# Optimization experiments

Hardware: AMD Instinct MI355X
Metric: run time of the kernel (lower is better)

## Reference

```python
"""Bidirectional hybrid encoder trunk: interleaved token mixers plus a squared-ReLU channel mixer.

Layer i uses token mixer (i mod 2): 0 = bidirectional RWKV-7 time mixing, 1 = chunked gMLP spatial gating.
Every layer: x += Mixer(RMSNorm(x)); x += SqReLU-MLP(RMSNorm(x)). One final RMSNorm at the end.
Input  x: (BATCH, SEQ, D_MODEL) float32.  Output: (BATCH, SEQ, D_MODEL).
"""
import jax, jax.numpy as jnp
from jax import lax

D_MODEL = 1024
BATCH = 2
SEQ = 8192
DEPTH = 2

N_MIXERS = 2
HEAD_DIM = 64
N_HEADS = D_MODEL // HEAD_DIM
DECAY_LORA = 64
ICLR_LORA = 64
GATE_LORA = 128
GN_EPS = 64e-5
N_DIR = 2
CHUNK = 128
GMLP_WIDTH = 2 * D_MODEL
GMLP_GROUP = 128
GMLP_GROUPS = GMLP_WIDTH // GMLP_GROUP
FFN_HIDDEN = 4 * D_MODEL
NORM_EPS = 1e-5
N_RWKV = (DEPTH + 1) // 2
N_GMLP = DEPTH // 2


def rms_norm(x, g):
    xf = x.astype(jnp.float32)
    y = xf * lax.rsqrt(jnp.mean(xf * xf, axis=-1, keepdims=True) + NORM_EPS)
    return (y * g.astype(jnp.float32)).astype(x.dtype)


def layer_norm(x, g, b):
    xf = x.astype(jnp.float32)
    mu = jnp.mean(xf, axis=-1, keepdims=True)
    xc = xf - mu
    var = jnp.mean(xc * xc, axis=-1, keepdims=True)
    y = xc * lax.rsqrt(var + NORM_EPS) * g.astype(jnp.float32) + b.astype(jnp.float32)
    return y.astype(x.dtype)


def centred_shift(x):
    x_prev = jnp.pad(x[:, :-1], ((0, 0), (1, 0), (0, 0)))
    x_next = jnp.pad(x[:, 1:], ((0, 0), (0, 1), (0, 0)))
    return 0.5 * (x_prev + x_next) - x


def wkv7_scan(r, w, k, v, a_vec, b_vec, reverse):
    """RWKV-7 generalised delta rule, all inputs (B, T, H, N) float32.
    S_t = S_{t-1} diag(w_t) + (S_{t-1} a_t) b_t^T + v_t k_t^T ;  o_t = S_t r_t.
    reverse=True runs the scan from the last position to the first."""
    B, T, H, N = r.shape
    xs = tuple(jnp.moveaxis(t, 1, 0) for t in (r, w, k, v, a_vec, b_vec))

    def step(S, inp):
        r_t, w_t, k_t, v_t, a_t, b_t = inp
        sa = jnp.einsum('bhvk,bhk->bhv', S, a_t)
        S = S * w_t[:, :, None, :] + sa[..., None] * b_t[:, :, None, :] + v_t[..., None] * k_t[:, :, None, :]
        o = jnp.einsum('bhvk,bhk->bhv', S, r_t)
        return S, o

    S0 = jnp.zeros((B, H, N, N), jnp.float32)
    _, o = lax.scan(step, S0, xs, reverse=reverse)
    return jnp.moveaxis(o, 0, 1)


def rwkv7_bidir(xn, mu, wr, wk, wv, wo, w0, w1, w2, a0, a1, a2, g1, g2, k_k, k_a, r_k, ln_g, ln_b):
    """Bidirectional RWKV-7 time mixing. xn: (B, T, D). Direction-specific decay (w*) and ICLR (a*) LoRAs."""
    B, T, D = xn.shape
    heads = lambda t: t.reshape(B, T, N_HEADS, HEAD_DIM)
    xx = centred_shift(xn)
    xr, xw, xk, xv, xa, xg = (xn + xx * mu[i] for i in range(6))
    r = heads(xr @ wr).astype(jnp.float32)
    k = heads(xk @ wk).astype(jnp.float32)
    v = heads(xv @ wv).astype(jnp.float32)
    g = jax.nn.sigmoid(xg @ g1) @ g2
    kk = k * k_k.reshape(N_HEADS, HEAD_DIM).astype(jnp.float32)
    kk = kk / jnp.maximum(jnp.sqrt(jnp.sum(kk * kk, axis=-1, keepdims=True)), 1e-12)
    k_a_h = k_a.reshape(N_HEADS, HEAD_DIM).astype(jnp.float32)
    r_k_f = r_k.astype(jnp.float32)
    scan_sum = jnp.zeros_like(r)
    bonus_sum = jnp.zeros_like(r)
    for d in range(N_DIR):
        w_log = -jax.nn.softplus(-(w0[d] + jnp.tanh(xw @ w1[d]) @ w2[d]).astype(jnp.float32)) - 0.5
        decay = heads(jnp.exp(-jnp.exp(w_log)))
        a = heads(jax.nn.sigmoid((a0[d] + (xa @ a1[d]) @ a2[d]).astype(jnp.float32)))
        k_d = k * (1.0 + (a - 1.0) * k_a_h)
        scan_sum = scan_sum + wkv7_scan(r, decay, k_d, v, -kk, kk * a, reverse=(d == 1))
        bonus_sum = bonus_sum + jnp.sum(r * k_d * r_k_f, axis=-1, keepdims=True) * v
    mu_h = jnp.mean(scan_sum, axis=-1, keepdims=True)
    oc = scan_sum - mu_h
    o = oc * lax.rsqrt(jnp.mean(oc * oc, axis=-1, keepdims=True) + GN_EPS)
    o = o.reshape(B, T, D) * ln_g.astype(jnp.float32) + ln_b.astype(jnp.float32)
    o = o + bonus_sum.reshape(B, T, D)
    return (o.astype(xn.dtype) * g) @ wo


def chunked_gmlp(xn, w_in, ln_g, ln_b, w_s, b_s, w_out):
    """Chunked spatial gating unit. xn: (B, T, D); w_s: (G, CHUNK, CHUNK) full (bidirectional); b_s: (G, CHUNK)."""
    B, T, D = xn.shape
    h = jax.nn.gelu(xn @ w_in, approximate=False)
    u, v = jnp.split(h, 2, axis=-1)
    v = layer_norm(v, ln_g, ln_b)
    v = v.reshape(B, T // CHUNK, CHUNK, GMLP_GROUPS, GMLP_GROUP)
    v = jnp.einsum('gij,bcjgd->bcigd', w_s, v) + jnp.transpose(b_s)[None, None, :, :, None]
    v = v.reshape(B, T, GMLP_WIDTH)
    return (u * v) @ w_out


def sqrelu_ffn(xn, w1, w2):
    h = jax.nn.relu(xn @ w1)
    return (h * h) @ w2


def setup_inputs(seed: int = 0) -> dict:
    key = jax.random.key(seed)
    ks = iter(jax.random.split(key, 40))
    nrm = lambda shape, scale: jax.random.normal(next(ks), shape, jnp.float32) * scale
    D, NR, NG = D_MODEL, N_RWKV, N_GMLP
    return {
        "x": nrm((BATCH, SEQ, D), 1.0),
        "mix_norm": 1.0 + nrm((DEPTH, D), 0.02),
        "ffn_norm": 1.0 + nrm((DEPTH, D), 0.02),
        "final_norm": 1.0 + nrm((D,), 0.02),
        "rwkv_mu": jax.random.uniform(next(ks), (NR, 6, D), jnp.float32),
        "rwkv_wr": nrm((NR, D, D), D ** -0.5),
        "rwkv_wk": nrm((NR, D, D), D ** -0.5),
        "rwkv_wv": nrm((NR, D, D), D ** -0.5),
        "rwkv_wo": nrm((NR, D, D), D ** -0.5),
        "rwkv_w0": jax.random.uniform(next(ks), (NR, N_DIR, D), jnp.float32, -6.0, 1.0),
        "rwkv_w1": nrm((NR, N_DIR, D, DECAY_LORA), D ** -0.5),
        "rwkv_w2": nrm((NR, N_DIR, DECAY_LORA, D), 0.1 * DECAY_LORA ** -0.5),
        "rwkv_a0": nrm((NR, N_DIR, D), 0.1),
        "rwkv_a1": nrm((NR, N_DIR, D, ICLR_LORA), D ** -0.5),
        "rwkv_a2": nrm((NR, N_DIR, ICLR_LORA, D), 0.1 * ICLR_LORA ** -0.5),
        "rwkv_g1": nrm((NR, D, GATE_LORA), D ** -0.5),
        "rwkv_g2": nrm((NR, GATE_LORA, D), GATE_LORA ** -0.5),
        "rwkv_k_k": 0.85 + nrm((NR, D), 0.02),
        "rwkv_k_a": 1.0 + nrm((NR, D), 0.02),
        "rwkv_r_k": nrm((NR, N_HEADS, HEAD_DIM), 0.1),
        "rwkv_ln_g": 1.0 + nrm((NR, D), 0.02),
        "rwkv_ln_b": nrm((NR, D), 0.02),
        "gmlp_w_in": nrm((NG, D, 2 * GMLP_WIDTH), D ** -0.5),
        "gmlp_ln_g": 1.0 + nrm((NG, GMLP_WIDTH), 0.02),
        "gmlp_ln_b": nrm((NG, GMLP_WIDTH), 0.02),
        "gmlp_w_s": nrm((NG, GMLP_GROUPS, CHUNK, CHUNK), CHUNK ** -0.5),
        "gmlp_b_s": 1.0 + nrm((NG, GMLP_GROUPS, CHUNK), 0.1),
        "gmlp_w_out": nrm((NG, GMLP_WIDTH, D), GMLP_WIDTH ** -0.5),
        "ffn_w1": nrm((DEPTH, D, FFN_HIDDEN), D ** -0.5),
        "ffn_w2": nrm((DEPTH, FFN_HIDDEN, D), FFN_HIDDEN ** -0.5),
    }


def reference(x, mix_norm, ffn_norm, final_norm, rwkv_mu, rwkv_wr, rwkv_wk, rwkv_wv, rwkv_wo,
              rwkv_w0, rwkv_w1, rwkv_w2, rwkv_a0, rwkv_a1, rwkv_a2, rwkv_g1, rwkv_g2,
              rwkv_k_k, rwkv_k_a, rwkv_r_k, rwkv_ln_g, rwkv_ln_b,
              gmlp_w_in, gmlp_ln_g, gmlp_ln_b, gmlp_w_s, gmlp_b_s, gmlp_w_out,
              ffn_w1, ffn_w2):
    for i in range(DEPTH):
        xn = rms_norm(x, mix_norm[i])
        j = i // N_MIXERS
        if i % N_MIXERS == 0:
            h = rwkv7_bidir(xn, rwkv_mu[j], rwkv_wr[j], rwkv_wk[j], rwkv_wv[j], rwkv_wo[j],
                            rwkv_w0[j], rwkv_w1[j], rwkv_w2[j], rwkv_a0[j], rwkv_a1[j], rwkv_a2[j],
                            rwkv_g1[j], rwkv_g2[j], rwkv_k_k[j], rwkv_k_a[j], rwkv_r_k[j],
                            rwkv_ln_g[j], rwkv_ln_b[j])
        else:
            h = chunked_gmlp(xn, gmlp_w_in[j], gmlp_ln_g[j], gmlp_ln_b[j], gmlp_w_s[j],
                             gmlp_b_s[j], gmlp_w_out[j])
        x = x + h
        x = x + sqrelu_ffn(rms_norm(x, ffn_norm[i]), ffn_w1[i], ffn_w2[i])
    return rms_norm(x, final_norm)
```

## Files before the change

kernel.hip:

```cpp
#include <hip/hip_runtime.h>
#include <hip/hip_cooperative_groups.h>
#include <cstdio>
#include <cstdint>
namespace cg = cooperative_groups;

#ifndef MK_SINGLE
#define MK_SINGLE 1
#endif

#define LAS __attribute__((address_space(3)))
typedef unsigned short bf16_t;
typedef short bf16x8 __attribute__((ext_vector_type(8)));
typedef float f32x4 __attribute__((ext_vector_type(4)));
typedef float f32x2 __attribute__((ext_vector_type(2)));
typedef unsigned u32x4 __attribute__((ext_vector_type(4)));
typedef unsigned u32x2 __attribute__((ext_vector_type(2)));

constexpr int BATCH = 2, T = 8192, D = 1024, FF = 4096, M = BATCH * T;
constexpr int NWAVES = 8, NTHR = 512;
constexpr float NORM_EPS = 1e-5f, GN_EPS = 64e-5f;

constexpr size_t MiB = 1u << 20;
constexpr size_t WS_SS = 0;
constexpr size_t WS_BAR = 1 * MiB + 65536;
// ... 209 lines not shown
template <bool BASE_F32> struct EpiRes {
    const float* basef; bf16_t* xb; float* ss;
    __device__ __forceinline__ void operator()(EPI_ARGS) const {
        const int col0 = u.pn * BM + wc * 32 + 8 * fq;
#pragma unroll
        EPI_ROWS { const int row = u.pm * BM + ai * HALF + wr * 64 + m * 16 + fr; const size_t off = (size_t)row * D + col0; float sq = 0.f;
#pragma unroll
            for (int bj = 0; bj < 2; ++bj) { f32x4 b0, b1;
                if (BASE_F32) { const float* bp = basef + off + bj * HALF; b0 = *(const f32x4*)bp; b1 = *(const f32x4*)(bp + 4); }
                else { const u32x4 w = *(const u32x4*)(xb + off + bj * HALF); float t[8]; unpack8(w, t); b0 = (f32x4){t[0], t[1], t[2], t[3]}; b1 = (f32x4){t[4], t[5], t[6], t[7]}; }
                const f32x4 v0 = acc[ai][bj][m][0] + b0, v1 = acc[ai][bj][m][1] + b1;
                *(u32x4*)(xb + off + bj * HALF) = pack8(v0, v1);
                sq += (v0[0] * v0[0] + v0[1] * v0[1]) + (v0[2] * v0[2] + v0[3] * v0[3]) + (v1[0] * v1[0] + v1[1] * v1[1]) + (v1[2] * v1[2] + v1[3] * v1[3]); }
            sq += __shfl_xor(sq, 16); sq += __shfl_xor(sq, 32);
            if (fq == 0) ss[(size_t)row * 16 + u.pn * 4 + wc] = sq; if (m & 1) asm volatile("" ::: "memory"); }
    }
};
struct EpiSq {
    bf16_t* H; const LAS float* RS;
    __device__ __forceinline__ void operator()(EPI_ARGS) const {
        const int col0 = u.pn * BM + wc * 32 + 8 * fq;
#pragma unroll
        EPI_ROWS { const int rl = ai * HALF + wr * 64 + m * 16 + fr; const float rs = RS[ui * 256 + rl]; bf16_t* rowp = H + (size_t)(u.pm * BM + rl) * FF + col0;
#pragma unroll
            for (int bj = 0; bj < 2; ++bj) { f32x4 v0 = acc[ai][bj][m][0] * rs, v1 = acc[ai][bj][m][1] * rs;
                for (int e = 0; e < 4; ++e) { const float a = fmaxf(v0[e], 0.f), b = fmaxf(v1[e], 0.f); v0[e] = a * a; v1[e] = b * b; }
                *(u32x4*)(rowp + bj * HALF) = pack8(v0, v1); } }
    }
};
struct EpiGelu {
    bf16_t* H; const LAS float* RS; f32x2* LNP;
    __device__ __forceinline__ void operator()(EPI_ARGS) const {
        const int col0 = u.pn * BM + wc * 32 + 8 * fq;
#pragma unroll
        EPI_ROWS { const int rl = ai * HALF + wr * 64 + m * 16 + fr; const float rs = RS[ui * 256 + rl]; const int row = u.pm * BM + rl; bf16_t* rowp = H + (size_t)row * FF + col0; float s = 0.f, q = 0.f;
#pragma unroll
            for (int bj = 0; bj < 2; ++bj) { f32x4 v0 = acc[ai][bj][m][0] * rs, v1 = acc[ai][bj][m][1] * rs;
                const f32x2 g0 = gelu_pk((f32x2){v0[0], v0[1]}), g1 = gelu_pk((f32x2){v0[2], v0[3]}), g2 = gelu_pk((f32x2){v1[0], v1[1]}), g3 = gelu_pk((f32x2){v1[2], v1[3]});
                v0 = (f32x4){g0.x, g0.y, g1.x, g1.y}; v1 = (f32x4){g2.x, g2.y, g3.x, g3.y};
                s += (v0[0] + v0[1]) + (v0[2] + v0[3]) + (v1[0] + v1[1]) + (v1[2] + v1[3]);
                q += (v0[0] * v0[0] + v0[1] * v0[1]) + (v0[2] * v0[2] + v0[3] * v0[3]) + (v1[0] * v1[0] + v1[1] * v1[1]) + (v1[2] * v1[2] + v1[3] * v1[3]);
                *(u32x4*)(rowp + bj * HALF) = pack8(v0, v1); }
            if (u.pn >= 8) { s += __shfl_xor(s, 16); s += __shfl_xor(s, 32); q += __shfl_xor(q, 16); q += __shfl_xor(q, 32);
                if (fq == 0) LNP[(size_t)row * 32 + (u.pn - 8) * 4 + wc] = (f32x2){s, q}; } }
    }
};
}

struct Args { const float* in[30]; float* out; unsigned char* ws; int ph_lo, ph_hi; };
struct Frame {
    LAS unsigned char* lds;
    int tid, lane, wave, G;
    float* out; unsigned char* ws;
};
#define LDS_WAIT() asm volatile("s_waitcnt lgkmcnt(0)" ::: "memory")

__device__ __forceinline__ void tr_item(const float* W, int ldw, bf16_t* WT, int ldt, int drow0, int dcol0, const float* ks, LAS float* scr, int k0, int n0, int lane) {
#pragma unroll 8
    for (int i = 0; i < 32; ++i) { const int kk = 2 * i + (lane >> 5); float v = W[(size_t)(k0 + kk) * ldw + n0 + (lane & 31)]; if (ks) v *= ks[k0 + kk]; scr[kk * 33 + (lane & 31)] = v; }
    LDS_WAIT(); asm volatile("" ::: "memory");
    const int c = lane & 7;
#pragma unroll
    for (int j = 0; j < 4; ++j) { const int n = (lane >> 3) + 8 * j; const LAS float* s = scr + (8 * c) * 33 + n;
        u32x4 o; o.x = cvt_pk_bf16(s[0 * 33], s[1 * 33]); o.y = cvt_pk_bf16(s[2 * 33], s[3 * 33]); o.z = cvt_pk_bf16(s[4 * 33], s[5 * 33]); o.w = cvt_pk_bf16(s[6 * 33], s[7 * 33]);
        *(u32x4*)(WT + (size_t)(drow0 + n0 + n) * ldt + dcol0 + k0 + 8 * c) = o; }
    LDS_WAIT(); asm volatile("" ::: "memory");
}
__device__ __forceinline__ void zero_item(bf16_t* WT, int ldt, int row0, int col0, int lane) {
#pragma unroll
    for (int j = 0; j < 4; ++j) { const int q = lane + 64 * j, r = q >> 3, c = q & 7; *(u32x4*)(WT + (size_t)(row0 + r) * ldt + col0 + 8 * c) = (u32x4){0u, 0u, 0u, 0u}; }
}
#define TR_MAT(W, KK, NN, WT, LDT, DR, DC, KS) { const int _n = ((KK) / 64) * ((NN) / 32); if (r < _n) { const int _nb = (NN) / 32; tr_item(W, NN, WT, LDT, DR, DC, KS, scr, 64 * (r / _nb), 32 * (r % _nb), F.lane); continue; } r -= _n; }

__device__ __forceinline__ void p0_phase(Frame& F, const Args& A) {
    LAS float* scr = (LAS float*)(F.lds + F.wave * 16384);
    const int gw = blockIdx.x * NWAVES + F.wave, NGW = F.G * NWAVES;
    bf16_t* WRKV = (bf16_t*)(F.ws + WS_WRKV); bf16_t* WO = (bf16_t*)(F.ws + WS_WO); bf16_t* L1 = (bf16_t*)(F.ws + WS_L1); bf16_t* L2 = (bf16_t*)(F.ws + WS_L2); bf16_t* G2 = (bf16_t*)(F.ws + WS_G2);
    const float* mu = A.in[4];
    constexpr int NZ1 = 128, NZ2 = 128;
    constexpr int NTOT = 4 * 512 + 2 * (4 * 32 + 64) + 4 * 32 + 64 + NZ1 + NZ2;
    for (int it = gw; it < NTOT; it += NGW) {
        int r = it;
        TR_MAT(A.in[5], 1024, 1024, WRKV, 1024, 0, 0, nullptr)
        TR_MAT(A.in[6], 1024, 1024, WRKV, 1024, 1024, 0, nullptr)
        TR_MAT(A.in[7], 1024, 1024, WRKV, 1024, 2048, 0, nullptr)
        TR_MAT(A.in[8], 1024, 1024, WO, 1024, 0, 0, nullptr)
        TR_MAT(A.in[10], 1024, 64, L1, 2048, 0, 0, nullptr)
        TR_MAT(A.in[10] + 1024 * 64, 1024, 64, L1, 2048, 64, 0, nullptr)
        TR_MAT(A.in[13], 1024, 64, L1, 2048, 128, 0, nullptr)
        TR_MAT(A.in[13] + 1024 * 64, 1024, 64, L1, 2048, 192, 0, nullptr)
        TR_MAT(A.in[15], 1024, 128, L1, 2048, 256, 0, nullptr)
        TR_MAT(A.in[10], 1024, 64, L1, 2048, 0, 1024, mu + 1 * D)
        TR_MAT(A.in[10] + 1024 * 64, 1024, 64, L1, 2048, 64, 1024, mu + 1 * D)
        TR_MAT(A.in[13], 1024, 64, L1, 2048, 128, 1024, mu + 4 * D)
        TR_MAT(A.in[13] + 1024 * 64, 1024, 64, L1, 2048, 192, 1024, mu + 4 * D)
        TR_MAT(A.in[15], 1024, 128, L1, 2048, 256, 1024, mu + 5 * D)
        TR_MAT(A.in[11], 64, 1024, L2, 128, 0, 0, nullptr)
        TR_MAT(A.in[11] + 64 * 1024, 64, 1024, L2, 128, 1024, 64, nullptr)
        TR_MAT(A.in[14], 64, 1024, L2, 128, 2048, 0, nullptr)
        TR_MAT(A.in[14] + 64 * 1024, 64, 1024, L2, 128, 3072, 64, nullptr)
        TR_MAT(A.in[16], 128, 1024, G2, 128, 0, 0, nullptr)
        if (r < NZ1) { zero_item(L1, 2048, 384 + 32 * (r / 32), 64 * (r % 32), F.lane); continue; } r -= NZ1;
        { const int grp = r / 32; zero_item(L2, 128, 32 * r, 64 * (1 - (grp & 1)), F.lane); }
    }
    const float* x = A.in[0]; const float* gn = A.in[1];
    bf16_t* XNXX = (bf16_t*)F.out; bf16_t* XR = (bf16_t*)(F.ws + WS_XR);
    f32x4 gv[4], m0[4], m2[4], m3[4];
#pragma unroll
    for (int j = 0; j < 4; ++j) { gv[j] = ((const f32x4*)gn)[64 * j + F.lane]; m0[j] = ((const f32x4*)mu)[64 * j + F.lane]; m2[j] = ((const f32x4*)(mu + 2 * D))[64 * j + F.lane]; m3[j] = ((const f32x4*)(mu + 3 * D))[64 * j + F.lane]; }
    for (int m = gw; m < M; m += NGW) {
        const int t = m & (T - 1); const bool hp = t > 0, hn = t < T - 1;
        const f32x4* xc = (const f32x4*)(x + (size_t)m * D) + F.lane; const f32x4* xp = xc - D / 4; const f32x4* xq = xc + D / 4;
        f32x4 vc[4], vp[4], vn[4]; float sc = 0.f, sp = 0.f, sn = 0.f; const f32x4 z4 = {0.f, 0.f, 0.f, 0.f};
#pragma unroll
        for (int j = 0; j < 4; ++j) { vc[j] = xc[64 * j]; vp[j] = hp ? xp[64 * j] : z4; vn[j] = hn ? xq[64 * j] : z4;
            sc += (vc[j].x * vc[j].x + vc[j].y * vc[j].y) + (vc[j].z * vc[j].z + vc[j].w * vc[j].w);
            sp += (vp[j].x * vp[j].x + vp[j].y * vp[j].y) + (vp[j].z * vp[j].z + vp[j].w * vp[j].w);
            sn += (vn[j].x * vn[j].x + vn[j].y * vn[j].y) + (vn[j].z * vn[j].z + vn[j].w * vn[j].w); }
        const float rc = 1.0f / sqrtf(wave_sum(sc) * (1.f / D) + NORM_EPS), rp = 1.0f / sqrtf(wave_sum(sp) * (1.f / D) + NORM_EPS), rn = 1.0f / sqrtf(wave_sum(sn) * (1.f / D) + NORM_EPS);
#pragma unroll
        for (int j = 0; j < 4; ++j) { const int col = 4 * (64 * j + F.lane);
            const f32x4 a = vc[j] * rc * gv[j], xx = (vp[j] * rp + vn[j] * rn) * gv[j] * 0.5f - a;
            const f32x4 vr = a + xx * m0[j], vk = a + xx * m2[j], vv = a + xx * m3[j];
            *(u32x2*)(XNXX + (size_t)m * 2048 + col) = (u32x2){cvt_pk_bf16(a[0], a[1]), cvt_pk_bf16(a[2], a[3])};
            *(u32x2*)(XNXX + (size_t)m * 2048 + 1024 + col) = (u32x2){cvt_pk_bf16(xx[0], xx[1]), cvt_pk_bf16(xx[2], xx[3])};
            *(u32x2*)(XR + (size_t)m * D + col) = (u32x2){cvt_pk_bf16(vr[0], vr[1]), cvt_pk_bf16(vr[2], vr[3])};
            *(u32x2*)(XR + (size_t)M * D + (size_t)m * D + col) = (u32x2){cvt_pk_bf16(vk[0], vk[1]), cvt_pk_bf16(vk[2], vk[3])};
            *(u32x2*)(XR + 2 * (size_t)M * D + (size_t)m * D + col) = (u32x2){cvt_pk_bf16(vv[0], vv[1]), cvt_pk_bf16(vv[2], vv[3])}; }
    }
}

__device__ __forceinline__ void convB_phase(Frame& F, const Args& A) {
    LAS float* scr = (LAS float*)(F.lds + F.wave * 16384);
    const int gw = blockIdx.x * NWAVES + F.wave, NGW = F.G * NWAVES;
    bf16_t* W1_0 = (bf16_t*)(F.ws + WS_W1_0); bf16_t* W2_0 = (bf16_t*)(F.ws + WS_W2_0); bf16_t* WIN = (bf16_t*)(F.ws + WS_WIN); bf16_t* WOUT = (bf16_t*)(F.ws + WS_WOUT);
    bf16_t* WSB = (bf16_t*)(F.ws + WS_WSB); bf16_t* W1_1 = (bf16_t*)(F.ws + WS_W1_1); bf16_t* W2_1 = (bf16_t*)(F.ws + WS_W2_1);
    constexpr int NTOT = 5 * 2048 + 1024 + 512;
    for (int it = gw; it < NTOT; it += NGW) {
        int r = it;
        TR_MAT(A.in[28], 1024, 4096, W1_0, 1024, 0, 0, A.in[2])
        TR_MAT(A.in[29], 4096, 1024, W2_0, 4096, 0, 0, nullptr)
        TR_MAT(A.in[22], 1024, 4096, WIN, 1024, 0, 0, A.in[1] + D)
        TR_MAT(A.in[28] + (size_t)D * FF, 1024, 4096, W1_1, 1024, 0, 0, A.in[2] + D)
        TR_MAT(A.in[29] + (size_t)D * FF, 4096, 1024, W2_1, 4096, 0, 0, nullptr)
        TR_MAT(A.in[27], 2048, 1024, WOUT, 2048, 0, 0, nullptr)
        { const float* s = A.in[25] + (size_t)r * 512 + F.lane * 8; const f32x4 a = *(const f32x4*)s, b = *(const f32x4*)(s + 4); *(u32x4*)(WSB + (size_t)r * 512 + F.lane * 8) = pack8(a, b); }
    }
}

constexpr int TC = 16, NCH = T / TC, SREC = 336;
template <int VAR>
__device__ __forceinline__ void scan_phase(Frame& F, const Args& A) {
    LAS float* BUF = (LAS float*)(F.lds);
    LAS float* OP = (LAS float*)(F.lds + 2 * TC * SREC * 4);
    const int tid = F.tid, lane = F.lane, wave = F.wave;
    const bool prod = wave >= 4; const int ptid = tid - 256;
    const bf16_t* Rg = (const bf16_t*)(F.ws + WS_R); const bf16_t* Kg = (const bf16_t*)(F.ws + WS_K); const bf16_t* Vg = (const bf16_t*)(F.ws + WS_V);
    const bf16_t* EWg = (const bf16_t*)F.out; const bf16_t* AAg = (const bf16_t*)(F.ws + WS_AA); bf16_t* ODg = (bf16_t*)(F.ws + WS_OD);
    for (int it0 = blockIdx.x; it0 < 256; it0 += F.G) {
        const int item = (F.G == 256) ? ((it0 & 7) * 32 + (it0 >> 3)) : it0;
        const int chain = item >> 2, quarter = item & 3, dir = chain & 1, bh = chain >> 1, b = bh >> 4, h = bh & 15, row0 = quarter * 16;
        const size_t boff = (size_t)b * T * D + h * 64;
        const bf16_t* Rp = Rg + boff; const bf16_t* Kp = Kg + boff; const bf16_t* Vp = Vg + boff;
        const bf16_t* Ep = EWg + (size_t)dir * M * D + boff; const bf16_t* Ap = AAg + (size_t)dir * M * D + boff; bf16_t* Op = ODg + (size_t)dir * M * D + boff + row0;
        const int pw = wave - 4, tq = lane >> 4, c4 = (lane & 15) * 4;
        u32x2 raw[4][5];
#pragma unroll
        for (int j = 0; j < 4; ++j) for (int q = 0; q < 5; ++q) raw[j][q] = (u32x2){0u, 0u};
        f32x4 kk4 = {0, 0, 0, 0}, ka4 = {0, 0, 0, 0};
        if (prod) { kk4 = *(const f32x4*)(A.in[17] + h * 64 + c4); ka4 = *(const f32x4*)(A.in[18] + h * 64 + c4); }
        asm volatile("s_waitcnt vmcnt(0)" : "+v"(kk4), "+v"(ka4) :: "memory");
#define SC_LOAD(c) do { _Pragma("unroll") for (int j = 0; j < 4; ++j) { const int step = (c) * TC + tq + 4 * j; const int tt = dir ? (T - 1 - step) : step; const size_t o = (size_t)tt * D + c4; \
        raw[j][0] = *(const u32x2*)(Rp + o); raw[j][1] = *(const u32x2*)(Kp + o); raw[j][2] = *(const u32x2*)(Vp + o); raw[j][3] = *(const u32x2*)(Ep + o); raw[j][4] = *(const u32x2*)(Ap + o); } } while (0)
#define SC_PROC(c) do { _Pragma("unroll") for (int j = 0; j < 4; ++j) { const int tl = tq + 4 * j; const u32x2 rr = raw[j][0], rk = raw[j][1], rv = raw[j][2], re = raw[j][3], ra = raw[j][4]; \
        const f32x4 r4 = {bf_lo(rr.x), bf_hi(rr.x), bf_lo(rr.y), bf_hi(rr.y)}, k4 = {bf_lo(rk.x), bf_hi(rk.x), bf_lo(rk.y), bf_hi(rk.y)}, v4 = {bf_lo(rv.x), bf_hi(rv.x), bf_lo(rv.y), bf_hi(rv.y)}; \
        const f32x4 e4 = {bf_lo(re.x), bf_hi(re.x), bf_lo(re.y), bf_hi(re.y)}, a4 = {bf_lo(ra.x), bf_hi(ra.x), bf_lo(ra.y), bf_hi(ra.y)}; \
        f32x4 kk = k4 * kk4; float ss = (kk[0] * kk[0] + kk[1] * kk[1]) + (kk[2] * kk[2] + kk[3] * kk[3]); ss = row16_allsum(ss); \
        const float inv = __builtin_amdgcn_rsqf(fmaxf(ss, 1e-24f)); kk = kk * inv; \
        f32x4 dec; dec[0] = __expf(-e4[0]); dec[1] = __expf(-e4[1]); dec[2] = __expf(-e4[2]); dec[3] = __expf(-e4[3]); \
        const f32x4 kd = k4 * (1.0f + (a4 - 1.0f) * ka4); \
        LAS float* dst = BUF + ((c) & 1) * TC * SREC + tl * SREC + c4; \
        *(LAS f32x4*)(dst) = dec; *(LAS f32x4*)(dst + 64) = -kk; *(LAS f32x4*)(dst + 128) = kk * a4; *(LAS f32x4*)(dst + 192) = kd; *(LAS f32x4*)(dst + 256) = r4; \
        if ((c4 >> 4) == quarter) *(LAS f32x4*)(BUF + ((c) & 1) * TC * SREC + tl * SREC + 320 + c4 - row0) = v4; } } while (0)
#define SC_RED(c, ok) do { const int row = lane & 15; const LAS float* src = OP + ((c) & 1) * TC * 256 + tq * 1024 + ((row >> 2) * 64 + (row & 3) * 16) * 4; \
        f32x4 o4 = {0.f, 0.f, 0.f, 0.f}; \
        _Pragma("unroll") for (int j = 0; j < 16; ++j) o4 += *(const LAS f32x4*)(src + (((j + row) & 15) << 2));     \
        _Pragma("unroll") for (int e = 0; e < 4; ++e) { const int step = (c) * TC + 4 * tq + e; const int tt = dir ? (T - 1 - step) : step; \
            if (ok) Op[(size_t)tt * D + row] = (bf16_t)(cvt_pk_bf16(o4[e], 0.f) & 0xffffu); } } while (0)
        if (prod) { SC_LOAD(pw); if (pw == 0) { SC_PROC(0); SC_LOAD(4); } }
        __syncthreads();
        f32x2 S01 = {0.f, 0.f}, S23 = {0.f, 0.f};
        const int ks = lane & 15, rl = lane >> 4;
        for (int c0 = 0; c0 < NCH; c0 += 4) {
#pragma unroll
        for (int cj = 0; cj < 4; ++cj) { const int c = c0 + cj;
            if (!prod || VAR == 5) { if (VAR != 2) {
                const LAS float* bp = BUF + (c & 1) * TC * SREC + ks * 4; const LAS float* vp = BUF + (c & 1) * TC * SREC + 320 + wave * 4 + rl;
                LAS float* op = OP + (c & 1) * TC * 256 + tid * 4;
                f32x4 oq = {0.f, 0.f, 0.f, 0.f};
                constexpr int PD = 2;
                f32x4 pw[PD], pa[PD], pb[PD], pk[PD], pr[PD]; float pv[PD];
#pragma unroll
                for (int j = 0; j < PD; ++j) { const LAS float* q = bp + j * SREC; pw[j] = *(const LAS f32x4*)(q); pa[j] = *(const LAS f32x4*)(q + 64); pb[j] = *(const LAS f32x4*)(q + 128); pk[j] = *(const LAS f32x4*)(q + 192); pr[j] = *(const LAS f32x4*)(q + 256); pv[j] = vp[j * SREC]; }
#pragma unroll
                for (int i = 0; i < TC; ++i) {
                    const int sl = i % PD;
                    const f32x4 w = pw[sl], a = pa[sl], bb = pb[sl], k = pk[sl], r = pr[sl]; const float v = pv[sl];
                    if (VAR != 3 && VAR != 5 && i + PD < TC) { const LAS float* q = bp + (i + PD) * SREC; pw[sl] = *(const LAS f32x4*)(q); pa[sl] = *(const LAS f32x4*)(q + 64); pb[sl] = *(const LAS f32x4*)(q + 128); pk[sl] = *(const LAS f32x4*)(q + 192); pr[sl] = *(const LAS f32x4*)(q + 256); pv[sl] = vp[(i + PD) * SREC]; }
                    f32x2 p = S01 * (f32x2){a[0], a[1]}; p = S23 * (f32x2){a[2], a[3]} + p;
                    float sa = p.x + p.y; if (VAR != 4) sa = row16_allsum(sa);
                    const f32x2 vk01 = (f32x2){k[0], k[1]} * v, vk23 = (f32x2){k[2], k[3]} * v;
                    const f32x2 t01 = (f32x2){bb[0], bb[1]} * sa + vk01, t23 = (f32x2){bb[2], bb[3]} * sa + vk23;
                    S01 = S01 * (f32x2){w[0], w[1]} + t01; S23 = S23 * (f32x2){w[2], w[3]} + t23;
                    f32x2 q2 = S01 * (f32x2){r[0], r[1]}; q2 = S23 * (f32x2){r[2], r[3]} + q2;
                    oq[i & 3] = q2.x + q2.y; if ((i & 3) == 3) *(LAS f32x4*)(op + (i >> 2) * 1024) = oq;
                }
            } } else if (VAR == 0 || VAR == 2) {
                if (pw == ((cj + 1) & 3)) { SC_PROC(c + 1); const int cl = (c + 5 < NCH) ? (c + 5) : (NCH - 1); SC_LOAD(cl); }
                if (pw == ((cj + 3) & 3)) { const int cr = c >= 1 ? c - 1 : 0; const bool ok = c >= 1 && VAR == 0; SC_RED(cr, ok); }
            }
            asm volatile("s_waitcnt lgkmcnt(0)" ::: "memory"); __builtin_amdgcn_s_barrier(); asm volatile("" ::: "memory");
        } }
        if (pw == 0) SC_RED(NCH - 1, VAR == 0);
        __syncthreads();
#undef SC_LOAD
#undef SC_PROC
#undef SC_RED
    }
}

__device__ __forceinline__ void z_phase(Frame& F, const Args& A) {
    const int gw = blockIdx.x * NWAVES + F.wave, NGW = F.G * NWAVES, col = F.lane * 16;
    const bf16_t* Rg = (const bf16_t*)(F.ws + WS_R); const bf16_t* Kg = (const bf16_t*)(F.ws + WS_K); const bf16_t* Vg = (const bf16_t*)(F.ws + WS_V);
    const bf16_t* A0 = (const bf16_t*)(F.ws + WS_AA); const bf16_t* A1 = A0 + (size_t)M * D; bf16_t* OF = (bf16_t*)(F.ws + WS_OD); const bf16_t* OB = OF + (size_t)M * D;
    float ka[16], rkc[16], lg[16], lb[16];
#pragma unroll
    for (int i = 0; i < 16; ++i) { ka[i] = A.in[18][col + i]; rkc[i] = A.in[19][col + i]; lg[i] = A.in[20][col + i]; lb[i] = A.in[21][col + i]; }
    for (int m = gw; m < M; m += NGW) {
        const size_t o = (size_t)m * D + col;
        float of[16], ob[16], r[16], k[16], v[16], a0[16], a1[16];
#define LD16(dst, P) { const u32x4 _a = *(const u32x4*)((P) + o), _b = *(const u32x4*)((P) + o + 8); float _t[8]; unpack8(_a, _t); for (int i = 0; i < 8; ++i) dst[i] = _t[i]; unpack8(_b, _t); for (int i = 0; i < 8; ++i) dst[8 + i] = _t[i]; }
        LD16(of, OF) LD16(ob, OB) LD16(r, Rg) LD16(k, Kg) LD16(v, Vg) LD16(a0, A0) LD16(a1, A1)
#undef LD16
        float s = 0.f, dot = 0.f;
#pragma unroll
        for (int i = 0; i < 16; ++i) { of[i] += ob[i]; s += of[i]; dot += r[i] * rkc[i] * k[i] * (2.0f + (a0[i] + a1[i] - 2.0f) * ka[i]); }
        s += __shfl_xor(s, 1); s += __shfl_xor(s, 2); dot += __shfl_xor(dot, 1); dot += __shfl_xor(dot, 2);
        const float mean = s * (1.f / 64.f); float q = 0.f;
#pragma unroll
        for (int i = 0; i < 16; ++i) { of[i] -= mean; q += of[i] * of[i]; }
        q += __shfl_xor(q, 1); q += __shfl_xor(q, 2);
        const float rstd = 1.0f / sqrtf(q * (1.f / 64.f) + GN_EPS);
        float z[16];
#pragma unroll
        for (int i = 0; i < 16; ++i) z[i] = of[i] * rstd * lg[i] + lb[i] + dot * v[i];
        u32x4 w0, w1; w0.x = cvt_pk_bf16(z[0], z[1]); w0.y = cvt_pk_bf16(z[2], z[3]); w0.z = cvt_pk_bf16(z[4], z[5]); w0.w = cvt_pk_bf16(z[6], z[7]);
        w1.x = cvt_pk_bf16(z[8], z[9]); w1.y = cvt_pk_bf16(z[10], z[11]); w1.z = cvt_pk_bf16(z[12], z[13]); w1.w = cvt_pk_bf16(z[14], z[15]);
        *(u32x4*)(OF + o) = w0; *(u32x4*)(OF + o + 8) = w1;
    }
}

__device__ __forceinline__ void rs_table(Frame& F, const pg8::StaticOrder& S) {
    LAS float* RS = (LAS float*)(F.lds + RS_OFF); const float* SS = (const float*)(F.ws + WS_SS);
    pg8::Unit u;
    for (int i = 0; i < 8 && S.next(i, u); ++i) {
        if (F.tid < 256) { const f32x4* p = (const f32x4*)(SS + (size_t)(u.pm * 256 + F.tid) * 16); const f32x4 a = p[0], b = p[1], c = p[2], d = p[3]; const f32x4 t = (a + b) + (c + d);
            RS[i * 256 + F.tid] = 1.0f / sqrtf(((t[0] + t[1]) + (t[2] + t[3])) * (1.f / D) + NORM_EPS); }
    }
    __syncthreads();
}

__device__ __forceinline__ void spatial_phase(Frame& F, const Args& A) {
    constexpr int LDW = 136;
    LAS bf16_t* WL = (LAS bf16_t*)(F.lds); LAS bf16_t* VL = (LAS bf16_t*)(F.lds + 128 * LDW * 2); LAS f32x2* ST = (LAS f32x2*)(F.lds + 2 * 128 * LDW * 2);
    bf16_t* H = (bf16_t*)(F.ws + WS_H); const bf16_t* WSB = (const bf16_t*)(F.ws + WS_WSB); const f32x2* LNP = (const f32x2*)(F.ws + WS_LNP);
    const float* lng = A.in[23]; const float* lnb = A.in[24]; const float* bs = A.in[26];
    const int tid = F.tid, lane = F.lane, wave = F.wave, fr = lane & 15, fq = lane >> 4;
    const int i0 = (wave >> 1) * 32, d0 = (wave & 1) * 64, cc = tid & 15;
    int gcur = -1; float gam[8], bet[8], bsv[2];
#pragma unroll
    for (int e = 0; e < 8; ++e) { gam[e] = 0.f; bet[e] = 0.f; }
    bsv[0] = bsv[1] = 0.f;
    u32x4 vraw[4]; f32x4 lnp[4];
#define SP_PREF(un_) do { const int c_ = (un_) >> 4, g_ = (un_) & 15; \
        _Pragma("unroll") for (int i = 0; i < 4; ++i) { const int j = (tid + 512 * i) >> 4; vraw[i] = *(const u32x4*)(H + (size_t)(c_ * 128 + j) * FF + 2048 + g_ * 128 + cc * 8); } \
        const f32x4* p_ = (const f32x4*)(LNP + (size_t)(c_ * 128 + (tid >> 2)) * 32) + (tid & 3) * 4; \
        _Pragma("unroll") for (int i = 0; i < 4; ++i) lnp[i] = p_[i]; } while (0)
    int un = blockIdx.x;
    if (un < 2048) SP_PREF(un);
    for (; un < 2048; un += F.G) {
        const int c = un >> 4, g = un & 15;
        if (g != gcur) {
            __syncthreads();
#pragma unroll
            for (int i = 0; i < 4; ++i) { const int q = tid + 512 * i, row = q >> 4, c8 = q & 15; *(LAS u32x4*)(WL + row * LDW + c8 * 8) = *(const u32x4*)(WSB + (size_t)g * 16384 + row * 128 + c8 * 8); }
#pragma unroll
            for (int e = 0; e < 8; ++e) { gam[e] = lng[g * 128 + cc * 8 + e]; bet[e] = lnb[g * 128 + cc * 8 + e]; }
            bsv[0] = bs[g * 128 + i0 + fr]; bsv[1] = bs[g * 128 + i0 + 16 + fr];
            gcur = g;
        }
        { float s_ = 0.f, q_ = 0.f;
#pragma unroll
          for (int i = 0; i < 4; ++i) { s_ += lnp[i][0] + lnp[i][2]; q_ += lnp[i][1] + lnp[i][3]; }
          s_ += __shfl_xor(s_, 1); s_ += __shfl_xor(s_, 2); q_ += __shfl_xor(q_, 1); q_ += __shfl_xor(q_, 2);
          const float mean = s_ * (1.f / 2048.f), var = q_ * (1.f / 2048.f) - mean * mean;
          if ((tid & 3) == 0) ST[tid >> 2] = (f32x2){mean, 1.0f / sqrtf(fmaxf(var, 0.f) + NORM_EPS)}; }
        __syncthreads();
#pragma unroll
        for (int i = 0; i < 4; ++i) { const int j = (tid + 512 * i) >> 4; float v[8]; unpack8(vraw[i], v);
            const f32x2 st = ST[j];
            for (int e = 0; e < 8; ++e) v[e] = (v[e] - st.x) * st.y * gam[e] + bet[e];
            u32x4 w; w.x = cvt_pk_bf16(v[0], v[1]); w.y = cvt_pk_bf16(v[2], v[3]); w.z = cvt_pk_bf16(v[4], v[5]); w.w = cvt_pk_bf16(v[6], v[7]);
            *(LAS u32x4*)(VL + j * LDW + cc * 8) = w; }
        __syncthreads();
        u32x2 uw[2][4];
#pragma unroll
        for (int mb = 0; mb < 2; ++mb) { const bf16_t* up = H + (size_t)(c * 128 + i0 + mb * 16 + fr) * FF + g * 128 + d0 + 4 * fq;
#pragma unroll
            for (int nb = 0; nb < 4; ++nb) uw[mb][nb] = *(const u32x2*)(up + nb * 16); }
        if (un + F.G < 2048) SP_PREF(un + F.G);
        f32x4 acc[2][4];
#pragma unroll
        for (int mb = 0; mb < 2; ++mb)
#pragma unroll
            for (int nb = 0; nb < 4; ++nb) acc[mb][nb] = (f32x4){0.f, 0.f, 0.f, 0.f};
#pragma unroll
        for (int kk = 0; kk < 4; ++kk) {
            bf16x8 wf[2], vf[4];
#pragma unroll
            for (int mb = 0; mb < 2; ++mb) wf[mb] = *(const LAS bf16x8*)(WL + (i0 + mb * 16 + fr) * LDW + kk * 32 + fq * 8);
#pragma unroll
            for (int nb = 0; nb < 4; ++nb) { const LAS bf16_t* p = VL + (kk * 32 + fq * 8) * LDW + d0 + nb * 16 + fr;
#pragma unroll
                for (int e = 0; e < 8; ++e) vf[nb][e] = (short)p[e * LDW]; }
#pragma unroll
            for (int mb = 0; mb < 2; ++mb)
#pragma unroll
                for (int nb = 0; nb < 4; ++nb) acc[mb][nb] = __builtin_amdgcn_mfma_f32_16x16x32_bf16(vf[nb], wf[mb], acc[mb][nb], 0, 0, 0);
        }
#pragma unroll
        for (int mb = 0; mb < 2; ++mb) { bf16_t* up = H + (size_t)(c * 128 + i0 + mb * 16 + fr) * FF + g * 128 + d0 + 4 * fq;
#pragma unroll
            for (int nb = 0; nb < 4; ++nb) { const f32x4 a = acc[mb][nb]; const u32x2 w = uw[mb][nb];
                const float o0 = (a[0] + bsv[mb]) * bf_lo(w.x), o1 = (a[1] + bsv[mb]) * bf_hi(w.x), o2 = (a[2] + bsv[mb]) * bf_lo(w.y), o3 = (a[3] + bsv[mb]) * bf_hi(w.y);
                *(u32x2*)(up + nb * 16) = (u32x2){cvt_pk_bf16(o0, o1), cvt_pk_bf16(o2, o3)}; } }
    }
#undef SP_PREF
    __syncthreads();
}

__device__ __forceinline__ void final_phase(Frame& F, const Args& A) {
    const int gw = blockIdx.x * NWAVES + F.wave, NGW = F.G * NWAVES, col = F.lane * 16;
    const bf16_t* XBp = (const bf16_t*)(F.ws + WS_XB);
    float gv[16];
#pragma unroll
    for (int i = 0; i < 16; ++i) gv[i] = A.in[3][col + i];
    for (int m = gw; m < M; m += NGW) {
        const u32x4 a = *(const u32x4*)(XBp + (size_t)m * D + col), b = *(const u32x4*)(XBp + (size_t)m * D + col + 8);
        float v[16]; { float t[8]; unpack8(a, t); for (int i = 0; i < 8; ++i) v[i] = t[i]; unpack8(b, t); for (int i = 0; i < 8; ++i) v[8 + i] = t[i]; }
        float s = 0.f;
#pragma unroll
        for (int i = 0; i < 16; ++i) s += v[i] * v[i];
        const float rs = 1.0f / sqrtf(wave_sum(s) * (1.f / D) + NORM_EPS);
        float* op = F.out + (size_t)m * D + col;
#pragma unroll
        for (int i = 0; i < 16; i += 4) *(f32x4*)(op + i) = (f32x4){v[i] * rs * gv[i], v[i + 1] * rs * gv[i + 1], v[i + 2] * rs * gv[i + 2], v[i + 3] * rs * gv[i + 3]};
    }
}

#define XB_TMO      128
#define XB_XCNT(j)  (256  + 64 * (j))
#define XB_XSUB(j)  (1280 + 64 * (j))
#define XB_XGEN(j)  (2304 + 64 * (j))
#define XB_TOP      3328
#define XB_TOPGEN   3392
#define XCD_BAR_WORDS 3456
#define XB_SPIN_CAP (1u << 18)
// ... 208 lines not shown
```

Measured before the change: 1.861 ms.

## Replace per-chunk block barriers in WKV scan with LDS flag producer-consumer handoff

The scan phase used to run producer and consumer waves in lockstep, with a workgroup barrier after every 16-step chunk. It now uses LDS counter flags and spin-waits: producers publish ready chunks, the four consumer waves each signal completion per chunk, and reducers wait on those counts. The staging buffer grows from 2 to 4 slots so producers can run further ahead. This is meant to remove barrier stalls and let consumer waves proceed independently. The cost is spin polling with s_sleep, a bounded-spin timeout that could silently break correctness if it fires, and more LDS use.

Result: no change. 1.848 ms (-0.7%).

```diff
diff --git a/kernel.hip b/kernel.hip
--- a/kernel.hip
+++ b/kernel.hip
@@ -385,7 +385,8 @@
 template <int VAR>
 __device__ __forceinline__ void scan_phase(Frame& F, const Args& A) {
     LAS float* BUF = (LAS float*)(F.lds);
-    LAS float* OP = (LAS float*)(F.lds + 2 * TC * SREC * 4);
+    LAS float* OP = (LAS float*)(F.lds + 4 * TC * SREC * 4);
+    LAS unsigned* FL = (LAS unsigned*)(F.lds + 4 * TC * SREC * 4 + 2 * TC * 256 * 4);
     const int tid = F.tid, lane = F.lane, wave = F.wave;
     const bool prod = wave >= 4; const int ptid = tid - 256;
     const bf16_t* Rg = (const bf16_t*)(F.ws + WS_R); const bf16_t* Kg = (const bf16_t*)(F.ws + WS_K); const bf16_t* Vg = (const bf16_t*)(F.ws + WS_V);
@@ -412,50 +413,66 @@
         const float inv = __builtin_amdgcn_rsqf(fmaxf(ss, 1e-24f)); kk = kk * inv; \
         f32x4 dec; dec[0] = __expf(-e4[0]); dec[1] = __expf(-e4[1]); dec[2] = __expf(-e4[2]); dec[3] = __expf(-e4[3]); \
         const f32x4 kd = k4 * (1.0f + (a4 - 1.0f) * ka4); \
-        LAS float* dst = BUF + ((c) & 1) * TC * SREC + tl * SREC + c4; \
+        LAS float* dst = BUF + ((c) & 3) * TC * SREC + tl * SREC + c4; \
         *(LAS f32x4*)(dst) = dec; *(LAS f32x4*)(dst + 64) = -kk; *(LAS f32x4*)(dst + 128) = kk * a4; *(LAS f32x4*)(dst + 192) = kd; *(LAS f32x4*)(dst + 256) = r4; \
-        if ((c4 >> 4) == quarter) *(LAS f32x4*)(BUF + ((c) & 1) * TC * SREC + tl * SREC + 320 + c4 - row0) = v4; } } while (0)
+        if ((c4 >> 4) == quarter) *(LAS f32x4*)(BUF + ((c) & 3) * TC * SREC + tl * SREC + 320 + c4 - row0) = v4; } } while (0)
 #define SC_RED(c, ok) do { const int row = lane & 15; const LAS float* src = OP + ((c) & 1) * TC * 256 + tq * 1024 + ((row >> 2) * 64 + (row & 3) * 16) * 4; \
         f32x4 o4 = {0.f, 0.f, 0.f, 0.f}; \
         _Pragma("unroll") for (int j = 0; j < 16; ++j) o4 += *(const LAS f32x4*)(src + (((j + row) & 15) << 2));     \
         _Pragma("unroll") for (int e = 0; e < 4; ++e) { const int step = (c) * TC + 4 * tq + e; const int tt = dir ? (T - 1 - step) : step; \
             if (ok) Op[(size_t)tt * D + row] = (bf16_t)(cvt_pk_bf16(o4[e], 0.f) & 0xffffu); } } while (0)
-        if (prod) { SC_LOAD(pw); if (pw == 0) { SC_PROC(0); SC_LOAD(4); } }
+#define SC_SPIN_GE(p_, v_) do { unsigned n_ = 0; while (*(volatile LAS unsigned*)(p_) < (unsigned)(v_)) { __builtin_amdgcn_s_sleep(1); if (++n_ > (1u << 22)) break; } asm volatile("" ::: "memory"); } while (0)
+        if (tid < 16) FL[tid] = 0u;
         __syncthreads();
-        f32x2 S01 = {0.f, 0.f}, S23 = {0.f, 0.f};
-        const int ks = lane & 15, rl = lane >> 4;
-        for (int c0 = 0; c0 < NCH; c0 += 4) {
-#pragma unroll
-        for (int cj = 0; cj < 4; ++cj) { const int c = c0 + cj;
-            if (!prod || VAR == 5) { if (VAR != 2) {
-                const LAS float* bp = BUF + (c & 1) * TC * SREC + ks * 4; const LAS float* vp = BUF + (c & 1) * TC * SREC + 320 + wave * 4 + rl;
+        if (prod) {
+            SC_LOAD(pw);
+#pragma nounroll
+            for (int m = 0; m < NCH / 4; ++m) {
+                const int k = pw + 4 * m;
+                SC_PROC(k);
+                asm volatile("s_waitcnt lgkmcnt(0)" ::: "memory");
+                if (lane == 0) *(volatile LAS unsigned*)(FL + pw) = (unsigned)(m + 1);
+                { const int kl = (k + 4 < NCH) ? k + 4 : NCH - 1; SC_LOAD(kl); }
+                SC_SPIN_GE(FL + 4 + pw, 4 * (m + 1));
+                SC_RED(k, true);
+                asm volatile("s_waitcnt lgkmcnt(0)" ::: "memory");
+                if (lane == 0) (void)__hip_atomic_fetch_add(FL + 8 + (k & 1), 1u, __ATOMIC_RELAXED, __HIP_MEMORY_SCOPE_WORKGROUP);
+            }
+        } else {
+            f32x2 S01 = {0.f, 0.f}, S23 = {0.f, 0.f};
+            const int ks = lane & 15, rl = lane >> 4;
+            unsigned fl_rdy = 0u, fl_red = 0u;
+#pragma nounroll
+            for (int c = 0; c < NCH; ++c) {
+                if (fl_rdy < (unsigned)((c >> 2) + 1)) SC_SPIN_GE(FL + (c & 3), (c >> 2) + 1);
+                if (c >= 2 && fl_red < (unsigned)(c >> 1)) SC_SPIN_GE(FL + 8 + (c & 1), c >> 1);
+                const LAS float* bp = BUF + (c & 3) * TC * SREC + ks * 4; const LAS float* vp = BUF + (c & 3) * TC * SREC + 320 + wave * 4 + rl;
                 LAS float* op = OP + (c & 1) * TC * 256 + tid * 4;
                 f32x4 oq = {0.f, 0.f, 0.f, 0.f};
                 constexpr int PD = 2;
-                f32x4 pw[PD], pa[PD], pb[PD], pk[PD], pr[PD]; float pv[PD];
-#pragma unroll
-                for (int j = 0; j < PD; ++j) { const LAS float* q = bp + j * SREC; pw[j] = *(const LAS f32x4*)(q); pa[j] = *(const LAS f32x4*)(q + 64); pb[j] = *(const LAS f32x4*)(q + 128); pk[j] = *(const LAS f32x4*)(q + 192); pr[j] = *(const LAS f32x4*)(q + 256); pv[j] = vp[j * SREC]; }
+                f32x4 pw_[PD], pa_[PD], pb_[PD], pk_[PD], pr_[PD]; float pv_[PD];
+#pragma unroll
+                for (int j = 0; j < PD; ++j) { const LAS float* q = bp + j * SREC; pw_[j] = *(const LAS f32x4*)(q); pa_[j] = *(const LAS f32x4*)(q + 64); pb_[j] = *(const LAS f32x4*)(q + 128); pk_[j] = *(const LAS f32x4*)(q + 192); pr_[j] = *(const LAS f32x4*)(q + 256); pv_[j] = vp[j * SREC]; }
 #pragma unroll
                 for (int i = 0; i < TC; ++i) {
                     const int sl = i % PD;
-                    const f32x4 w = pw[sl], a = pa[sl], bb = pb[sl], k = pk[sl], r = pr[sl]; const float v = pv[sl];
-                    if (VAR != 3 && VAR != 5 && i + PD < TC) { const LAS float* q = bp + (i + PD) * SREC; pw[sl] = *(const LAS f32x4*)(q); pa[sl] = *(const LAS f32x4*)(q + 64); pb[sl] = *(const LAS f32x4*)(q + 128); pk[sl] = *(const LAS f32x4*)(q + 192); pr[sl] = *(const LAS f32x4*)(q + 256); pv[sl] = vp[(i + PD) * SREC]; }
+                    const f32x4 w = pw_[sl], a = pa_[sl], bb = pb_[sl], k = pk_[sl], r = pr_[sl]; const float v = pv_[sl];
+                    if (i == 10) { fl_rdy = *(volatile LAS unsigned*)(FL + ((c + 1) & 3)); fl_red = *(volatile LAS unsigned*)(FL + 8 + ((c + 1) & 1)); }
+                    if (i + PD < TC) { const LAS float* q = bp + (i + PD) * SREC; pw_[sl] = *(const LAS f32x4*)(q); pa_[sl] = *(const LAS f32x4*)(q + 64); pb_[sl] = *(const LAS f32x4*)(q + 128); pk_[sl] = *(const LAS f32x4*)(q + 192); pr_[sl] = *(const LAS f32x4*)(q + 256); pv_[sl] = vp[(i + PD) * SREC]; }
                     f32x2 p = S01 * (f32x2){a[0], a[1]}; p = S23 * (f32x2){a[2], a[3]} + p;
-                    float sa = p.x + p.y; if (VAR != 4) sa = row16_allsum(sa);
+                    float sa = p.x + p.y; sa = row16_allsum(sa);
                     const f32x2 vk01 = (f32x2){k[0], k[1]} * v, vk23 = (f32x2){k[2], k[3]} * v;
                     const f32x2 t01 = (f32x2){bb[0], bb[1]} * sa + vk01, t23 = (f32x2){bb[2], bb[3]} * sa + vk23;
                     S01 = S01 * (f32x2){w[0], w[1]} + t01; S23 = S23 * (f32x2){w[2], w[3]} + t23;
                     f32x2 q2 = S01 * (f32x2){r[0], r[1]}; q2 = S23 * (f32x2){r[2], r[3]} + q2;
                     oq[i & 3] = q2.x + q2.y; if ((i & 3) == 3) *(LAS f32x4*)(op + (i >> 2) * 1024) = oq;
                 }
-            } } else if (VAR == 0 || VAR == 2) {
-                if (pw == ((cj + 1) & 3)) { SC_PROC(c + 1); const int cl = (c + 5 < NCH) ? (c + 5) : (NCH - 1); SC_LOAD(cl); }
-                if (pw == ((cj + 3) & 3)) { const int cr = c >= 1 ? c - 1 : 0; const bool ok = c >= 1 && VAR == 0; SC_RED(cr, ok); }
+                asm volatile("s_waitcnt lgkmcnt(0)" ::: "memory");
+                if (lane == 0) (void)__hip_atomic_fetch_add(FL + 4 + (c & 3), 1u, __ATOMIC_RELAXED, __HIP_MEMORY_SCOPE_WORKGROUP);
             }
-            asm volatile("s_waitcnt lgkmcnt(0)" ::: "memory"); __builtin_amdgcn_s_barrier(); asm volatile("" ::: "memory");
-        } }
-        if (pw == 0) SC_RED(NCH - 1, VAR == 0);
+        }
         __syncthreads();
+#undef SC_SPIN_GE
 #undef SC_LOAD
 #undef SC_PROC
 #undef SC_RED
```
